# Optimization experiments

Hardware: AMD Instinct MI355X
Metric: run time of the kernel (lower is better)

The kernel has to match this reference:

```python
"""Hybrid bidirectional encoder trunk (DEPTH interleaved layers) applied to two request
groups with the same weights.

Layer i uses token mixer (i mod 2): 0 -> windowed grouped-query attention (+-128 tokens,
per-head sink logit), 1 -> LongNet-style dilated attention with head groups
(window, dilation) = (128,1), (512,4), (2048,16), combined by softmax denominators.
Every layer: x += mixer(rmsnorm(x)); x += swiglu(rmsnorm(x)).
Both mixers use QK-norm and a shared T5 relative-position bias table.

Inputs : x_prompt (BATCH, SEQ, D_MODEL), x_sample (DEC_BATCH, DEC_SEQ, D_MODEL), weights.
Outputs: (y_prompt (BATCH, SEQ, D_MODEL), y_sample (DEC_BATCH, DEC_SEQ, D_MODEL)).
"""
import math
import jax, jax.numpy as jnp
from jax import lax
import numpy as np

D_MODEL = 1024
BATCH = 16
SEQ = 2048
DEPTH = 2
DEC_BATCH = 8
DEC_SEQ = 8192

N_HEADS = 16
N_KV_HEADS = 4
HEAD_DIM = D_MODEL // N_HEADS
Q_WIDTH = N_HEADS * HEAD_DIM
KV_WIDTH = N_KV_HEADS * HEAD_DIM
QKV_WIDTH = Q_WIDTH + 2 * KV_WIDTH
A_HALF_WINDOW = 128
A_BLOCK = 128
DILATED_GROUPS = ((128, 1), (512, 4), (2048, 16))
B_BLOCK = 64
NUM_BUCKETS = 32
MAX_DISTANCE = 1024
D_FF = ((8 * D_MODEL // 3 + 255) // 256) * 256
N_A_LAYERS = (DEPTH + 1) // 2
N_B_LAYERS = DEPTH // 2
EPS = 1e-6
NEG = -1e30


def rms_norm(x, g):
    xf = x.astype(jnp.float32)
    y = xf * lax.rsqrt(jnp.mean(xf * xf, axis=-1, keepdims=True) + EPS)
    return (y * g.astype(jnp.float32)).astype(x.dtype)


def t5_buckets(rel):
    """Bidirectional T5 bucketing of integer offsets rel = key_pos - query_pos (numpy, static)."""
    nb = NUM_BUCKETS // 2
    max_exact = nb // 2
    n = np.abs(rel)
    large = max_exact + (np.log(np.maximum(n, 1) / max_exact)
                         / math.log(MAX_DISTANCE / max_exact) * (nb - max_exact)).astype(np.int32)
    large = np.minimum(large, nb - 1)
    return ((rel > 0).astype(np.int32) * nb + np.where(n < max_exact, n, large)).astype(np.int32)


def relative_bias(rel_table, blk, dil):
    """Bias (H, blk, 3*blk) for a query block against its 3-block key window; token offset = dil * step offset."""
    qi = np.arange(blk)[:, None]
    kj = np.arange(3 * blk)[None, :]
    buckets = t5_buckets(dil * (kj - blk - qi))
    return jnp.take(rel_table, jnp.asarray(buckets), axis=0).transpose(2, 0, 1).astype(jnp.float32)


def banded_attention(q, k, v, bias, blk, half_window, sink):
    """Windowed GQA |i-j| <= half_window, in banded blocks of blk queries vs 3*blk keys.
    q (N, L, H, Dh); k, v (N, L, G, Dh); bias (H, blk, 3blk); sink (H,) or None.
    Returns o (N, L, H, Dh) float32 and log softmax denominator lse (N, L, H) float32."""
    N, L, H, Dh = q.shape
    G = k.shape[2]
    R = H // G
    nb = -(-L // blk)
    pad = nb * blk - L
    qp = jnp.pad(q, ((0, 0), (0, pad), (0, 0), (0, 0)))
    kp = jnp.pad(k, ((0, 0), (blk, blk + pad), (0, 0), (0, 0)))
    vp = jnp.pad(v, ((0, 0), (blk, blk + pad), (0, 0), (0, 0)))
    rel = np.arange(3 * blk)[None, :] - blk - np.arange(blk)[:, None]
    band = jnp.asarray(np.abs(rel) <= half_window)
    bias_g = bias.reshape(G, R, blk, 3 * blk)
    scale = Dh ** -0.5

    def one_block(n):
        start = n * blk
        qb = lax.dynamic_slice_in_dim(qp, start, blk, axis=1).reshape(N, blk, G, R, Dh).astype(jnp.float32)
        kb = lax.dynamic_slice_in_dim(kp, start, 3 * blk, axis=1).astype(jnp.float32)
        vb = lax.dynamic_slice_in_dim(vp, start, 3 * blk, axis=1).astype(jnp.float32)
        kpos = start - blk + jnp.arange(3 * blk)
        valid = jnp.logical_and(band, ((kpos >= 0) & (kpos < L))[None, :])
        s = jnp.einsum('nqgrd,nkgd->ngrqk', qb, kb) * scale + bias_g
        s = jnp.where(valid, s, NEG)
        lse = jax.nn.logsumexp(s, axis=-1)
        if sink is not None:
            lse = jnp.logaddexp(lse, sink.astype(jnp.float32).reshape(G, R)[None, :, :, None])
        p = jnp.exp(s - lse[..., None])
        o = jnp.einsum('ngrqk,nkgd->nqgrd', p, vb).reshape(N, blk, H, Dh)
        return o, lse.transpose(0, 3, 1, 2).reshape(N, blk, H)

    o, lse = lax.map(one_block, jnp.arange(nb))
    o = jnp.moveaxis(o, 0, 1).reshape(N, nb * blk, H, Dh)[:, :L]
    lse = jnp.moveaxis(lse, 0, 1).reshape(N, nb * blk, H)[:, :L]
    return o, lse


def split_heads(qkv_g, Bn, S):
    q = qkv_g[..., :Q_WIDTH].reshape(Bn, S, N_HEADS, HEAD_DIM)
    k = qkv_g[..., Q_WIDTH:Q_WIDTH + KV_WIDTH].reshape(Bn, S, N_KV_HEADS, HEAD_DIM)
    v = qkv_g[..., Q_WIDTH + KV_WIDTH:].reshape(Bn, S, N_KV_HEADS, HEAD_DIM)
    return q, k, v


def mixer_windowed(h, w_qkv, q_gain, k_gain, sink, w_o, rel_table):
    Bn, S, _ = h.shape
    q, k, v = split_heads(h @ w_qkv, Bn, S)
    q = rms_norm(q, q_gain)
    k = rms_norm(k, k_gain)
    bias = relative_bias(rel_table, A_BLOCK, 1)
    o, _ = banded_attention(q, k, v, bias, A_BLOCK, A_HALF_WINDOW, sink)
    return o.astype(h.dtype).reshape(Bn, S, Q_WIDTH) @ w_o


def mixer_dilated(h, w_qkv, q_gain, k_gain, w_o, rel_table):
    Bn, S, _ = h.shape
    qkv = h @ w_qkv
    outs, lses = [], []
    for gi, (window, dil) in enumerate(DILATED_GROUPS):
        q, k, v = split_heads(qkv[..., gi * QKV_WIDTH:(gi + 1) * QKV_WIDTH], Bn, S)
        q = rms_norm(q, q_gain[gi])
        k = rms_norm(k, k_gain[gi])
        Ls = S // dil
        fold = lambda t: t.reshape(Bn, Ls, dil, t.shape[2], HEAD_DIM).swapaxes(1, 2).reshape(Bn * dil, Ls, t.shape[2], HEAD_DIM)
        bias = relative_bias(rel_table, B_BLOCK, dil)
        o, lse = banded_attention(fold(q), fold(k), fold(v), bias, B_BLOCK, window // (2 * dil), None)
        outs.append(o.reshape(Bn, dil, Ls, N_HEADS, HEAD_DIM).swapaxes(1, 2).reshape(Bn, S, N_HEADS, HEAD_DIM))
        lses.append(lse.reshape(Bn, dil, Ls, N_HEADS).swapaxes(1, 2).reshape(Bn, S, N_HEADS))
    wts = jax.nn.softmax(jnp.stack(lses), axis=0)
    o = jnp.einsum('gbsh,gbshd->bshd', wts, jnp.stack(outs))
    return o.astype(h.dtype).reshape(Bn, S, Q_WIDTH) @ w_o


def swiglu(h, w_gate_up, w_down):
    gu = h @ w_gate_up
    return (jax.nn.silu(gu[..., :D_FF]) * gu[..., D_FF:]) @ w_down


def trunk(x, rel_table, norm_attn, norm_ffn, a_w_qkv, a_q_gain, a_k_gain, a_sink, a_w_o,
          b_w_qkv, b_q_gain, b_k_gain, b_w_o, ffn_w_gate_up, ffn_w_down):
    for i in range(DEPTH):
        h = rms_norm(x, norm_attn[i])
        j = i // 2
        if i % 2 == 0:
            x = x + mixer_windowed(h, a_w_qkv[j], a_q_gain[j], a_k_gain[j], a_sink[j], a_w_o[j], rel_table)
        else:
            x = x + mixer_dilated(h, b_w_qkv[j], b_q_gain[j], b_k_gain[j], b_w_o[j], rel_table)
        x = x + swiglu(rms_norm(x, norm_ffn[i]), ffn_w_gate_up[i], ffn_w_down[i])
    return x


def setup_inputs(seed: int = 0) -> dict:
    key = jax.random.key(seed)
    ks = jax.random.split(key, 16)
    f32 = jnp.float32
    nrm = lambda k, shape, s: jax.random.normal(k, shape, f32) * s
    n_grp = len(DILATED_GROUPS)
    return {
        "x_prompt": nrm(ks[0], (BATCH, SEQ, D_MODEL), 1.0),
        "x_sample": nrm(ks[1], (DEC_BATCH, DEC_SEQ, D_MODEL), 1.0),
        "rel_table": nrm(ks[2], (NUM_BUCKETS, N_HEADS), 0.5),
        "norm_attn": 1.0 + nrm(ks[3], (DEPTH, D_MODEL), 0.02),
        "norm_ffn": 1.0 + nrm(ks[4], (DEPTH, D_MODEL), 0.02),
        "a_w_qkv": nrm(ks[5], (N_A_LAYERS, D_MODEL, QKV_WIDTH), D_MODEL ** -0.5),
        "a_q_gain": 1.0 + nrm(ks[6], (N_A_LAYERS, HEAD_DIM), 0.02),
        "a_k_gain": 1.0 + nrm(ks[7], (N_A_LAYERS, HEAD_DIM), 0.02),
        "a_sink": nrm(ks[8], (N_A_LAYERS, N_HEADS), 1.0),
        "a_w_o": nrm(ks[9], (N_A_LAYERS, Q_WIDTH, D_MODEL), Q_WIDTH ** -0.5),
        "b_w_qkv": nrm(ks[10], (N_B_LAYERS, D_MODEL, n_grp * QKV_WIDTH), D_MODEL ** -0.5),
        "b_q_gain": 1.0 + nrm(ks[11], (N_B_LAYERS, n_grp, HEAD_DIM), 0.02),
        "b_k_gain": 1.0 + nrm(ks[12], (N_B_LAYERS, n_grp, HEAD_DIM), 0.02),
        "b_w_o": nrm(ks[13], (N_B_LAYERS, Q_WIDTH, D_MODEL), Q_WIDTH ** -0.5),
        "ffn_w_gate_up": nrm(ks[14], (DEPTH, D_MODEL, 2 * D_FF), D_MODEL ** -0.5),
        "ffn_w_down": nrm(ks[15], (DEPTH, D_FF, D_MODEL), D_FF ** -0.5),
    }


def reference(x_prompt, x_sample, rel_table, norm_attn, norm_ffn, a_w_qkv, a_q_gain, a_k_gain,
              a_sink, a_w_o, b_w_qkv, b_q_gain, b_k_gain, b_w_o, ffn_w_gate_up, ffn_w_down):
    y_prompt = trunk(x_prompt, rel_table, norm_attn, norm_ffn, a_w_qkv, a_q_gain, a_k_gain, a_sink, a_w_o,
                     b_w_qkv, b_q_gain, b_k_gain, b_w_o, ffn_w_gate_up, ffn_w_down)
    y_sample = trunk(x_sample, rel_table, norm_attn, norm_ffn, a_w_qkv, a_q_gain, a_k_gain, a_sink, a_w_o,
                     b_w_qkv, b_q_gain, b_k_gain, b_w_o, ffn_w_gate_up, ffn_w_down)
    return (y_prompt, y_sample)
```

## Files before the change

### kernel.hip

```cpp
#include <hip/hip_runtime.h>
#include <hip/hip_cooperative_groups.h>
#include <cstdio>
#include <cstdint>
namespace cg = cooperative_groups;
namespace pg8 {
#define PG8_LAS __attribute__((address_space(3)))
typedef unsigned short bf16_t;
typedef short bf16x8 __attribute__((ext_vector_type(8)));
typedef float f32x4 __attribute__((ext_vector_type(4)));
typedef unsigned u32x4 __attribute__((ext_vector_type(4)));
constexpr int BM = 256, BK = 64, HALF = 128, HTB = HALF * BK * 2  , STAGE_BYTES = 8 * HTB, NXCD = 8, WGM = 8;

__host__ __device__ __forceinline__ int lds_byte(int r, int c) { const int st = (r >> 4) * 2 + (c >> 5), rr = r & 15, cc = c & 31, ob = rr * 64 + cc * 2; return st * 1024 + (ob ^ (((ob >> 9) & 1) << 5)); }
__host__ __device__ __forceinline__ void stage_rc(int b, int& R, int& C) { const int st = b / 1024, sb = b % 1024, swz = sb ^ (((sb >> 9) & 1) << 5); R = (st >> 1) * 16 + swz / 64; C = (st & 1) * 32 + (swz % 64) / 2; }
__host__ __device__ __forceinline__ int perm32(int rho) { const int n = rho >> 4, i = rho & 15; return 8 * (i >> 2) + 4 * n + (i & 3); }

struct Unit { int pm, pn; };
struct Gemm { const bf16_t* A; const bf16_t* Bt; int M, N, K; };

struct StaticOrder {
    int nM, nN, nwg, G, c;
    __host__ __device__ void init(int M, int N, int G_, int c_) { nM = M / BM; nN = N / BM; nwg = nM * nN; G = G_; c = c_; }
    __host__ __device__ bool next(int i, Unit& u) const {
        const long L = (long)i * G + c; if (L >= nwg) return false;
        int wgid = (int)L; { const int q = nwg / NXCD, r = nwg % NXCD, xcd = wgid % NXCD, off = wgid / NXCD; wgid = (xcd < r ? xcd * (q + 1) : r * (q + 1) + (xcd - r) * q) + off; }
        const int nig = WGM * nN, gid = wgid / nig, fm = gid * WGM, gsz = (nM - fm) < WGM ? (nM - fm) : WGM;
        u.pm = fm + ((wgid % nig) % gsz); u.pn = (wgid % nig) / gsz; return true;
    }
    __device__ __forceinline__ void a_ready(const Unit&) const {}
    __device__ __forceinline__ void done(const Unit&) const {}
};

typedef __bf16 bf16x2_hw __attribute__((ext_vector_type(2)));
typedef float f32x2_hw __attribute__((ext_vector_type(2)));
__device__ __forceinline__ unsigned cvt_pk_bf16(float lo, float hi) { f32x2_hw v = {lo, hi}; bf16x2_hw b = __builtin_convertvector(v, bf16x2_hw); return __builtin_bit_cast(unsigned, b); }

struct EpiBf16 {
    static constexpr bool PERM = true, AFTER_DRAIN = false;
    bf16_t* O; int ldc; int dsh; int split;
    __device__ __forceinline__ void operator()(const f32x4 (&acc)[2][2][4][2], const Unit& u, int wr, int wc, int fr, int fq) const {
        const int row0 = u.pm * BM + wr * 64 + fr; const int col0 = u.pn * BM + wc * 32 + 8 * fq;
        const int lsh = (u.pm * BM < split) ? 11 : 13, lmask = (1 << lsh) - 1;
#pragma unroll
        for (int ai = 0; ai < 2; ++ai)
#pragma unroll
            for (int m = 0; m < 4; ++m) { const int row = row0 + ai * HALF + m * 16, rs = row - split, pos = rs & lmask;
                const int orow = dsh ? (row - pos) + ((pos & ((1 << dsh) - 1)) << (lsh - dsh)) + (pos >> dsh) : row;
                bf16_t* rowp = O + (size_t)orow * ldc + col0;
#pragma unroll
                for (int bj = 0; bj < 2; ++bj) { const f32x4 v0 = acc[ai][bj][m][0], v1 = acc[ai][bj][m][1];
                    u32x4 w; w.x = cvt_pk_bf16(v0[0], v0[1]); w.y = cvt_pk_bf16(v0[2], v0[3]); w.z = cvt_pk_bf16(v1[0], v1[1]); w.w = cvt_pk_bf16(v1[2], v1[3]);
                    *(u32x4*)(rowp + bj * HALF) = w; } }
    }
};
struct EpiSwiglu {
    static constexpr bool PERM = true, AFTER_DRAIN = false;
    bf16_t* O; int ldc;
    __device__ __forceinline__ static float act(float g, float up) { return g * up * __builtin_amdgcn_rcpf(1.0f + __builtin_amdgcn_exp2f(-1.44269504089f * g)); }
    __device__ __forceinline__ void operator()(const f32x4 (&acc)[2][2][4][2], const Unit& u, int wr, int wc, int fr, int fq) const {
        const int row0 = u.pm * BM + wr * 64 + fr; const int col0 = u.pn * HALF + wc * 32 + 8 * fq;
#pragma unroll
        for (int ai = 0; ai < 2; ++ai)
#pragma unroll
            for (int m = 0; m < 4; ++m) { bf16_t* rowp = O + (size_t)(row0 + ai * HALF + m * 16) * ldc + col0;
                const f32x4 g0 = acc[ai][0][m][0], g1 = acc[ai][0][m][1], u0 = acc[ai][1][m][0], u1 = acc[ai][1][m][1];
                u32x4 w; w.x = cvt_pk_bf16(act(g0[0], u0[0]), act(g0[1], u0[1])); w.y = cvt_pk_bf16(act(g0[2], u0[2]), act(g0[3], u0[3]));
                w.z = cvt_pk_bf16(act(g1[0], u1[0]), act(g1[1], u1[1])); w.w = cvt_pk_bf16(act(g1[2], u1[2]), act(g1[3], u1[3]));
                *(u32x4*)rowp = w; }
    }
};
struct EpiResid {
    static constexpr bool PERM = true, AFTER_DRAIN = false;
    const float* base0; const float* base1; int split; float* out; int ldc;
    __device__ __forceinline__ void operator()(const f32x4 (&acc)[2][2][4][2], const Unit& u, int wr, int wc, int fr, int fq) const {
        const int row0 = u.pm * BM + wr * 64 + fr; const int col0 = u.pn * BM + wc * 32 + 8 * fq;
        const float* bb = (u.pm * BM < split) ? base0 : base1 - (size_t)split * ldc;
#pragma unroll
        for (int ai = 0; ai < 2; ++ai)
#pragma unroll
            for (int m = 0; m < 4; ++m) { const size_t off = (size_t)(row0 + ai * HALF + m * 16) * ldc + col0;
#pragma unroll
                for (int bj = 0; bj < 2; ++bj) {
                    const f32x4 b0 = *(const f32x4*)(bb + off + bj * HALF), b1 = *(const f32x4*)(bb + off + bj * HALF + 4);
                    *(f32x4*)(out + off + bj * HALF) = b0 + acc[ai][bj][m][0]; *(f32x4*)(out + off + bj * HALF + 4) = b1 + acc[ai][bj][m][1]; } }
    }
};


template <class Epi, class Sched, bool ALIGN_EPI = false, bool SP2 = false>
__device__ __forceinline__ void gemm_phase(PG8_LAS unsigned char* lds, const Gemm g, const Sched& S, const Epi& E, const int tid) {
    const int wid = __builtin_amdgcn_readfirstlane(tid >> 6), lane = tid & 63, wr = wid >> 2, wc = wid & 3, fr = lane & 15, fq = lane >> 4;
    const int K = g.K, nt = K / BK;
    unsigned voffA[2], voffB[2];
#pragma unroll
    for (int i = 0; i < 2; ++i) { int R, C; stage_rc(tid * 16 + i * 8192, R, C); const int Rb = Epi::PERM ? ((R & ~31) + perm32(R & 31)) : R;
        voffA[i] = (unsigned)(R * K + C) * 2u; voffB[i] = (unsigned)(Rb * K + C) * 2u; }
    const size_t kstep = (size_t)(BK * 2);
    const size_t hstep = (size_t)HALF * K * 2;
    const size_t tstep = 2 * hstep;
    const unsigned ldsw = (unsigned)wid * 1024u;
    const int aoff = lds_byte(wr * 64 + fr, fq * 8), boff = lds_byte(wc * 32 + fr, fq * 8);
#define PG8_SA(b, h) (((b) * 2 + (h)) * HTB)
#define PG8_SB(b, h) ((4 + (b) * 2 + (h)) * HTB)
#define PG8_STAGE(bufoff, gbase, voff) do { _Pragma("unroll") for (int _i = 0; _i < 2; ++_i) \
        __builtin_amdgcn_global_load_lds((const unsigned*)((const char*)(gbase) + (voff)[_i]), (PG8_LAS unsigned*)(lds + (bufoff) + ldsw + _i * 8192), 16, 0, 0); } while (0)
#define PG8_LDA(dst, b, h) do { _Pragma("unroll") for (int m = 0; m < 4; ++m) _Pragma("unroll") for (int k = 0; k < 2; ++k) dst[m][k] = *(const PG8_LAS bf16x8*)(lds + PG8_SA(b, h) + aoff + m * 2048 + k * 1024); } while (0)
#define PG8_LDB(dst, b, h) do { _Pragma("unroll") for (int n = 0; n < 2; ++n) _Pragma("unroll") for (int k = 0; k < 2; ++k) dst[n][k] = *(const PG8_LAS bf16x8*)(lds + PG8_SB(b, h) + boff + n * 2048 + k * 1024); } while (0)
#define PG8_MMA(ai, bj, At, Bt) do { __builtin_amdgcn_s_setprio(1); _Pragma("unroll") for (int m = 0; m < 4; ++m) _Pragma("unroll") for (int n = 0; n < 2; ++n) _Pragma("unroll") for (int k = 0; k < 2; ++k) \
        acc[ai][bj][m][n] = __builtin_amdgcn_mfma_f32_16x16x32_bf16(Bt[n][k], At[m][k], acc[ai][bj][m][n], 0, 0, 0); __builtin_amdgcn_s_setprio(0); } while (0)
#define PG8_WAIT_V(n) asm volatile("s_waitcnt vmcnt(" #n ")" ::: "memory")
#define PG8_WAIT_L(n) asm volatile("s_waitcnt lgkmcnt(" #n ")" ::: "memory")
#define PG8_BAR __builtin_amdgcn_s_barrier()
#define PG8_SCHED __builtin_amdgcn_sched_barrier(0)
    Unit cur, nxt; int ui = 0;
    if (!S.next(0, cur)) return;
    f32x4 acc[2][2][4][2];
#pragma unroll
    for (int a = 0; a < 2; ++a)
#pragma unroll
        for (int b = 0; b < 2; ++b)
#pragma unroll
            for (int m = 0; m < 4; ++m)
#pragma unroll
                for (int n = 0; n < 2; ++n) acc[a][b][m][n] = (f32x4){0.f, 0.f, 0.f, 0.f};
    bf16x8 At[4][2], B0[2][2], B1[2][2];
    const char* cA = (const char*)g.A + (size_t)cur.pm * tstep; const char* cB = (const char*)g.Bt + (size_t)cur.pn * tstep;
    S.a_ready(cur);
    if constexpr (SP2) {
        PG8_STAGE(PG8_SB(0, 0), cB, voffB); PG8_STAGE(PG8_SB(0, 1), cB + hstep, voffB); PG8_STAGE(PG8_SA(0, 0), cA, voffA); PG8_STAGE(PG8_SA(0, 1), cA + hstep, voffA);
        if (wr == 1) PG8_BAR;
        PG8_WAIT_V(2); PG8_BAR;
        PG8_STAGE(PG8_SB(1, 0), cB + kstep, voffB); PG8_STAGE(PG8_SA(1, 0), cA + kstep, voffA); PG8_STAGE(PG8_SB(1, 1), cB + hstep + kstep, voffB);
        PG8_WAIT_V(6); PG8_BAR;
    } else {
        PG8_STAGE(PG8_SB(0, 0), cB, voffB); PG8_STAGE(PG8_SA(0, 0), cA, voffA); PG8_STAGE(PG8_SB(0, 1), cB + hstep, voffB); PG8_STAGE(PG8_SA(0, 1), cA + hstep, voffA);
        if (wr == 1) PG8_BAR;
        PG8_WAIT_V(4); PG8_BAR;
        PG8_STAGE(PG8_SB(1, 0), cB + kstep, voffB); PG8_STAGE(PG8_SA(1, 0), cA + kstep, voffA); PG8_STAGE(PG8_SB(1, 1), cB + hstep + kstep, voffB);
        PG8_WAIT_V(6); PG8_BAR;
    }
    for (;;) {
        const bool has_next = S.next(ui + 1, nxt);
        const char* nA = has_next ? (const char*)g.A + (size_t)nxt.pm * tstep : cA; const char* nB = has_next ? (const char*)g.Bt + (size_t)nxt.pn * tstep : cB;
        for (int t = 0; t < nt; t += 2) {
            const bool last = (t == nt - 2);
            const char* a1 = cA + (size_t)(t + 1) * kstep;
            const char* a2 = last ? nA : cA + (size_t)(t + 2) * kstep; const char* b2 = last ? nB : cB + (size_t)(t + 2) * kstep;
            const char* a3 = a2 + kstep; const char* b3 = b2 + kstep;
            if (last && has_next) S.a_ready(nxt);
            if constexpr (SP2) {
            PG8_LDB(B0, 0, 0); PG8_LDB(B1, 0, 1); PG8_SCHED; PG8_LDA(At, 0, 0); PG8_STAGE(PG8_SA(1, 1), a1 + hstep, voffA);
            PG8_WAIT_V(8); PG8_WAIT_L(0); PG8_BAR; PG8_MMA(0, 0, At, B0); PG8_MMA(0, 1, At, B1); PG8_BAR; PG8_SCHED;
            PG8_LDA(At, 0, 1); PG8_STAGE(PG8_SB(0, 0), b2, voffB); PG8_STAGE(PG8_SB(0, 1), b2 + hstep, voffB); PG8_STAGE(PG8_SA(0, 0), a2, voffA);
            PG8_WAIT_V(8); PG8_WAIT_L(0); PG8_BAR; PG8_MMA(1, 0, At, B0); PG8_MMA(1, 1, At, B1); PG8_BAR; PG8_SCHED;
            PG8_LDB(B0, 1, 0); PG8_LDB(B1, 1, 1); PG8_SCHED; PG8_LDA(At, 1, 0); PG8_STAGE(PG8_SA(0, 1), a2 + hstep, voffA);
            PG8_WAIT_V(8); PG8_WAIT_L(0); PG8_BAR; PG8_MMA(0, 0, At, B0); PG8_MMA(0, 1, At, B1); PG8_BAR; PG8_SCHED;
            PG8_LDA(At, 1, 1); PG8_STAGE(PG8_SB(1, 0), b3, voffB); PG8_STAGE(PG8_SB(1, 1), b3 + hstep, voffB); PG8_STAGE(PG8_SA(1, 0), a3, voffA);
            PG8_WAIT_V(8); PG8_WAIT_L(0); PG8_BAR; PG8_MMA(1, 0, At, B0); PG8_MMA(1, 1, At, B1); PG8_BAR; PG8_SCHED;
            } else {
            PG8_LDB(B0, 0, 0); PG8_SCHED; PG8_LDA(At, 0, 0); PG8_STAGE(PG8_SA(1, 1), a1 + hstep, voffA);
            PG8_WAIT_L(8); PG8_BAR; PG8_WAIT_L(0); PG8_MMA(0, 0, At, B0); PG8_BAR; PG8_SCHED;
            PG8_LDB(B1, 0, 1); PG8_STAGE(PG8_SB(0, 0), b2, voffB);
            PG8_BAR; PG8_WAIT_L(0); PG8_MMA(0, 1, At, B1); PG8_BAR;
            PG8_LDA(At, 0, 1); PG8_STAGE(PG8_SA(0, 0), a2, voffA);
            PG8_BAR; PG8_WAIT_L(0); PG8_MMA(1, 0, At, B0); PG8_BAR; PG8_SCHED;
            PG8_STAGE(PG8_SB(0, 1), b2 + hstep, voffB);
            PG8_WAIT_V(6); PG8_BAR; PG8_MMA(1, 1, At, B1); PG8_BAR;
            PG8_LDB(B0, 1, 0); PG8_SCHED; PG8_LDA(At, 1, 0); PG8_STAGE(PG8_SA(0, 1), a2 + hstep, voffA);
            PG8_WAIT_L(8); PG8_BAR; PG8_WAIT_L(0); PG8_MMA(0, 0, At, B0); PG8_BAR; PG8_SCHED;
            PG8_LDB(B1, 1, 1); PG8_STAGE(PG8_SB(1, 0), b3, voffB);
            PG8_BAR; PG8_WAIT_L(0); PG8_MMA(0, 1, At, B1); PG8_BAR;
            PG8_LDA(At, 1, 1); PG8_STAGE(PG8_SA(1, 0), a3, voffA);
            PG8_BAR; PG8_WAIT_L(0); PG8_MMA(1, 0, At, B0); PG8_BAR; PG8_SCHED;
            PG8_STAGE(PG8_SB(1, 1), b3 + hstep, voffB);
            PG8_WAIT_V(6); PG8_BAR; PG8_MMA(1, 1, At, B1); PG8_BAR;
            }
        }
        if constexpr (ALIGN_EPI) { if (wr == 0) PG8_BAR; }
        if constexpr (!Epi::AFTER_DRAIN) { E(acc, cur, wr, wc, fr, fq); S.done(cur); }
        if (!has_next) break;
#pragma unroll
        for (int a = 0; a < 2; ++a)
#pragma unroll
            for (int b = 0; b < 2; ++b)
#pragma unroll
                for (int m = 0; m < 4; ++m)
#pragma unroll
                    for (int n = 0; n < 2; ++n) acc[a][b][m][n] = (f32x4){0.f, 0.f, 0.f, 0.f};
        cur = nxt; cA = nA; cB = nB; ++ui;
        if constexpr (ALIGN_EPI) { if (wr == 1) PG8_BAR; }
    }
    PG8_WAIT_V(0);
    if constexpr (!ALIGN_EPI) { if (wr == 0) PG8_BAR; }
    PG8_BAR;
    if constexpr (Epi::AFTER_DRAIN) { E.fused(acc, cur, wr, wc, fr, fq, lds, wid, lane); S.done(cur); }
#undef PG8_SA
#undef PG8_SB
#undef PG8_STAGE
#undef PG8_LDA
#undef PG8_LDB
#undef PG8_MMA
#undef PG8_WAIT_V
#undef PG8_WAIT_L
#undef PG8_BAR
#undef PG8_SCHED
}
}

constexpr int NWAVES = 8;
constexpr int D = 1024, DFF = 2816, NQKV = 1536;
constexpr int ROWS_P = 16 * 2048, ROWS_S = 8 * 8192, M = ROWS_P + ROWS_S;
constexpr float EPS = 1e-6f, LOG2E = 1.44269504089f;
#ifndef MK_SINGLE
#define MK_SINGLE 1
#endif
constexpr int NPHASES = 18;
#ifndef PROBE_DIAG
#define PROBE_DIAG 0
#endif
#ifndef REPEAT_N
#define REPEAT_N 4
#endif
#ifndef REPEAT_MASK
#define REPEAT_MASK 0
#endif

constexpr size_t MiB = 1u << 20;
constexpr size_t WS_WQKVA = 2 * MiB;
constexpr size_t WS_WOA   = 5 * MiB;
constexpr size_t WS_WQKVB = 7 * MiB;
constexpr size_t WS_WOB   = 16 * MiB;
constexpr size_t WS_WGU   = 18 * MiB;
constexpr size_t WS_WDN   = 40 * MiB;
constexpr size_t WS_H     = 64 * MiB;
constexpr size_t WS_QKV   = 256 * MiB;
constexpr size_t WS_O0    = 544 * MiB;
constexpr size_t WS_O1    = 736 * MiB;
constexpr size_t WS_LSE   = 928 * MiB;
constexpr size_t WS_ACT   = 256 * MiB;
constexpr size_t WS_END   = 944 * MiB;
static_assert(WS_ACT + (size_t)M * DFF * 2 <= WS_LSE && WS_LSE + (size_t)2 * M * 16 * 4 <= WS_END, "ws map");

constexpr int LDS_BYTES = 147456;

#define LAS __attribute__((address_space(3)))
typedef unsigned short bf16;
typedef float f32x4 __attribute__((ext_vector_type(4)));
typedef float f32x16 __attribute__((ext_vector_type(16)));
typedef short bf16x8 __attribute__((ext_vector_type(8)));
typedef short s16x4 __attribute__((ext_vector_type(4)));
typedef unsigned u32x4 __attribute__((ext_vector_type(4)));
typedef unsigned u32x2 __attribute__((ext_vector_type(2)));
using pg8::cvt_pk_bf16;
__device__ __forceinline__ float bf2f(short s) { return __builtin_bit_cast(float, (unsigned)(unsigned short)s << 16); }
__device__ __forceinline__ float wave_sum(float v) {
#pragma unroll
    for (int o = 1; o < 64; o <<= 1) v += __shfl_xor(v, o);
    return v;
}

struct Args { const float* in[16]; float* out; unsigned char* ws; int ph_lo, ph_hi; };

__device__ __forceinline__ void transpose_item(const float* W, int K, int N, bf16* WT, int k0, int n0, int drow0, LAS float* scr, int lane) {
#pragma unroll 8
    for (int i = 0; i < 32; ++i) { const int kk = 2 * i + (lane >> 5); scr[kk * 33 + (lane & 31)] = W[(size_t)(k0 + kk) * N + n0 + (lane & 31)]; }
    asm volatile("s_waitcnt lgkmcnt(0)" ::: "memory");
    const int c = lane & 7;
#pragma unroll
    for (int j = 0; j < 4; ++j) { const int n = (lane >> 3) + 8 * j; const LAS float* s = scr + (8 * c) * 33 + n;
        u32x4 o; o.x = cvt_pk_bf16(s[0 * 33], s[1 * 33]); o.y = cvt_pk_bf16(s[2 * 33], s[3 * 33]); o.z = cvt_pk_bf16(s[4 * 33], s[5 * 33]); o.w = cvt_pk_bf16(s[6 * 33], s[7 * 33]);
        *(u32x4*)(WT + (size_t)(drow0 + n) * K + k0 + 8 * c) = o; }
    asm volatile("s_waitcnt lgkmcnt(0)" ::: "memory");
}
__device__ __forceinline__ void prologue_weights(const Args& a, LAS unsigned char* lds, int gw, int NGW, int wave, int lane) {
    LAS float* scr = (LAS float*)(lds + wave * 16384);
    unsigned char* ws = a.ws;
    constexpr int I_QA = 16 * 48, I_O = 16 * 32, I_QB = 16 * 144, I_GU = 16 * 176, I_DN = 44 * 32;
    constexpr int NITEMS = I_QA + I_O + I_QB + I_O + 2 * I_GU + 2 * I_DN;
    for (int it = gw; it < NITEMS; it += NGW) {
        int r = it;
        if (r < I_QA) { transpose_item(a.in[5], D, NQKV, (bf16*)(ws + WS_WQKVA), 64 * (r / 48), 32 * (r % 48), 32 * (r % 48), scr, lane); continue; } r -= I_QA;
        if (r < I_O)  { transpose_item(a.in[9], D, D, (bf16*)(ws + WS_WOA), 64 * (r / 32), 32 * (r % 32), 32 * (r % 32), scr, lane); continue; } r -= I_O;
        if (r < I_QB) { transpose_item(a.in[10], D, 3 * NQKV, (bf16*)(ws + WS_WQKVB), 64 * (r / 144), 32 * (r % 144), 32 * (r % 144), scr, lane); continue; } r -= I_QB;
        if (r < I_O)  { transpose_item(a.in[13], D, D, (bf16*)(ws + WS_WOB), 64 * (r / 32), 32 * (r % 32), 32 * (r % 32), scr, lane); continue; } r -= I_O;
        if (r < 2 * I_GU) { const int l = r / I_GU; r -= l * I_GU; const int n0 = 32 * (r % 176); const int f = n0 < DFF ? n0 : n0 - DFF;
            const int drow = 256 * (f / 128) + (n0 < DFF ? 0 : 128) + (f % 128);
            transpose_item(a.in[14] + (size_t)l * D * 2 * DFF, D, 2 * DFF, (bf16*)(ws + WS_WGU) + (size_t)l * 2 * DFF * D, 64 * (r / 176), n0, drow, scr, lane); continue; } r -= 2 * I_GU;
        { const int l = r / I_DN; r -= l * I_DN;
            transpose_item(a.in[15] + (size_t)l * DFF * D, DFF, D, (bf16*)(ws + WS_WDN) + (size_t)l * D * DFF, 64 * (r / 32), 32 * (r % 32), 32 * (r % 32), scr, lane); }
    }
}
__device__ __forceinline__ void norm_phase(const float* x0, const float* x1, const float* g, bf16* H, int gw, int NGW, int lane) {
    f32x4 gv[4];
#pragma unroll
    for (int j = 0; j < 4; ++j) gv[j] = *(const f32x4*)(g + 4 * lane + 256 * j);
    for (int m = gw; m < M; m += NGW) {
        const float* xr = (m < ROWS_P) ? x0 + (size_t)m * D : x1 + (size_t)(m - ROWS_P) * D;
        f32x4 v[4]; float s = 0.f;
#pragma unroll
        for (int j = 0; j < 4; ++j) { v[j] = *(const f32x4*)(xr + 4 * lane + 256 * j); s += (v[j].x * v[j].x + v[j].y * v[j].y) + (v[j].z * v[j].z + v[j].w * v[j].w); }
        const float rstd = 1.0f / sqrtf(wave_sum(s) * (1.0f / D) + EPS);
        bf16* orow = H + (size_t)m * D + 4 * lane;
#pragma unroll
        for (int j = 0; j < 4; ++j) { const f32x4 t = v[j] * rstd * gv[j]; u32x2 o; o.x = cvt_pk_bf16(t.x, t.y); o.y = cvt_pk_bf16(t.z, t.w); *(u32x2*)(orow + 256 * j) = o; }
    }
}

__device__ __forceinline__ float xhalf_max(float m) { auto rr = __builtin_amdgcn_permlane32_swap(__builtin_bit_cast(unsigned, m), __builtin_bit_cast(unsigned, m), false, false); return fmaxf(__builtin_bit_cast(float, rr[0]), __builtin_bit_cast(float, rr[1])); }
__device__ __forceinline__ float xhalf_sum(float m) { auto rr = __builtin_amdgcn_permlane32_swap(__builtin_bit_cast(unsigned, m), __builtin_bit_cast(unsigned, m), false, false); return __builtin_bit_cast(float, rr[0]) + __builtin_bit_cast(float, rr[1]); }
struct AttU { int kvh, rowp, rown, Ls, t0; };
__device__ __forceinline__ AttU att_decode(int kvh, int tile, int dsh) {
    AttU a; a.kvh = kvh; int seq_row0, lsh, tin;
    if (tile < 512) { seq_row0 = (tile >> 5) * 2048; lsh = 11; tin = tile & 31; }
    else { const int t2 = tile - 512; seq_row0 = ROWS_P + (t2 >> 7) * 8192; lsh = 13; tin = t2 & 127; }
    const int tsh = lsh - dsh - 6, r = tin >> tsh; a.Ls = 1 << (lsh - dsh); a.rown = seq_row0 + r; a.rowp = seq_row0 + r * a.Ls; a.t0 = (tin & ((1 << tsh) - 1)) * 64; return a;
}
__device__ __forceinline__ bool att_unit(int i, int G, int bid, int& kvh, int& tile) {
    constexpr int NT = 16 * 32 + 8 * 128;
    if (G == 256) { const int xcd = bid & 7; kvh = xcd & 3; tile = (2 * i + (xcd >> 2)) * 32 + (bid >> 3); return tile < NT; }
    const int u = bid + i * G; kvh = u & 3; tile = u >> 2; return tile < NT;
}
template <int HW, int MODE, int DIAG = 0>
__device__ __forceinline__ void attn_phase(LAS unsigned char* lds, const bf16* __restrict__ QKV, bf16* O, const bf16* P1, float* LSEw, const float* LSE0, const float* LSE1,
                                           int dsh, const float* gq, const float* gk, const float* sink, const float* rel_table, int G, int bid, const int tid) {
    constexpr int NK = 64 + 2 * HW, KST = 144, VST = NK * 2 + 8, TBN = 2 * HW + 64, NPASS = NK / 64;
    constexpr int NVIT = NK * 2, NVI = (NVIT + 511) / 512;
    constexpr int KS_OFF = 0, VT_OFF = NK * KST, TB_OFF = VT_OFF + 64 * VST, GQ_OFF = TB_OFF + 16 * TBN * 4;
    static_assert(GQ_OFF + 256 + 16 <= 131072, "attention LDS");
    const int lane = tid & 63, w = __builtin_amdgcn_readfirstlane(tid >> 6), hh = w >> 1, half = w & 1;
    const int ql = lane & 31, g2 = lane >> 5;
    const int skk = tid >> 3, sdc = tid & 7;
    float gkr[8];
#pragma unroll
    for (int i = 0; i < 8; ++i) gkr[i] = gk[sdc * 8 + i];
    LAS float* Tb = (LAS float*)(lds + TB_OFF);
    LAS float* Gq = (LAS float*)(lds + GQ_OFF);
    LAS float* Sh = (LAS float*)(lds + GQ_OFF + 256);
    if (tid < 64) Gq[tid] = gq[tid] * (0.125f * LOG2E);
    int tb_kvh = -1;
    bf16x8 kraw[NPASS], vraw[NVI][4], qr[4];
#define ATT_LOADS(au) do { \
        const bf16* base_ = QKV + (size_t)(au).rowp * NQKV; \
          \
        _Pragma("unroll") for (int p = 0; p < NPASS; ++p) { int t = (au).t0 - HW + p * 64 + skk; t = t < 0 ? 0 : (t >= (au).Ls ? (au).Ls - 1 : t); \
            kraw[p] = *(const bf16x8*)(base_ + (size_t)t * NQKV + D + (au).kvh * 64 + sdc * 8); } \
        _Pragma("unroll") for (int iv = 0; iv < NVI; ++iv) { const int it = tid + 512 * iv, kg = (it < NVIT ? it : tid) >> 3; \
            _Pragma("unroll") for (int jj = 0; jj < 4; ++jj) { int t = (au).t0 - HW + 4 * kg + jj; t = t < 0 ? 0 : (t >= (au).Ls ? (au).Ls - 1 : t); \
                vraw[iv][jj] = *(const bf16x8*)(base_ + (size_t)t * NQKV + D + 256 + (au).kvh * 64 + sdc * 8); } } \
        { const bf16* qp_ = base_ + (size_t)((au).t0 + 32 * half + ql) * NQKV + ((au).kvh * 4 + hh) * 64 + 8 * g2; \
            _Pragma("unroll") for (int ks = 0; ks < 4; ++ks) qr[ks] = *(const bf16x8*)(qp_ + 16 * ks); } \
    } while (0)
    int ui = 0, ukvh, utile;
    bool have = att_unit(0, G, bid, ukvh, utile);
    AttU cu = att_decode(have ? ukvh : 0, have ? utile : 0, dsh);
    ATT_LOADS(cu);
    for (; have; ++ui) {
        const int kvh = cu.kvh, t0 = cu.t0, Ls = cu.Ls;
        const int h = kvh * 4 + hh;
        const int rowq = cu.rown + ((t0 + 32 * half + ql) << dsh);
        if (kvh != tb_kvh) {
            float gqm = 0.f, gkm = 0.f;
            for (int i = 0; i < 64; ++i) { gqm = fmaxf(gqm, fabsf(gq[i])); gkm = fmaxf(gkm, fabsf(gk[i])); }
            float sh[4];
#pragma unroll
            for (int hq = 0; hq < 4; ++hq) { float bm = -1e30f; for (int b = 0; b < 32; ++b) bm = fmaxf(bm, rel_table[b * 16 + kvh * 4 + hq]); sh[hq] = (8.0f * gqm * gkm + bm) * LOG2E; }
            if (tid < 4) Sh[tid] = tid == 0 ? sh[0] : tid == 1 ? sh[1] : tid == 2 ? sh[2] : sh[3];
            for (int e = tid; e < 16 * TBN; e += NWAVES * 64) {
                const int hq = e / (4 * TBN), b4 = (e / TBN) & 3, j = e % TBN, idx = j + 3 - b4, rel = idx - 31 - HW; float v = -1e30f;
                if (rel >= -HW && rel <= HW) { const int off = rel * (1 << dsh), n = off < 0 ? -off : off;
                    int b = n < 8 ? n : (n < 15 ? 8 : n < 27 ? 9 : n < 50 ? 10 : n < 91 ? 11 : n < 166 ? 12 : n < 305 ? 13 : n < 559 ? 14 : 15);
                    b += off > 0 ? 16 : 0; v = rel_table[b * 16 + kvh * 4 + hq] * LOG2E - (hq == 0 ? sh[0] : hq == 1 ? sh[1] : hq == 2 ? sh[2] : sh[3]); }
                Tb[e] = v; }
            tb_kvh = kvh;
        }
        if (DIAG >= 3) { _Pragma("unroll") for (int p = 0; p < NPASS; ++p) asm volatile("" :: "v"(kraw[p])); _Pragma("unroll") for (int iv = 0; iv < NVI; ++iv) _Pragma("unroll") for (int jj = 0; jj < 4; ++jj) asm volatile("" :: "v"(vraw[iv][jj])); }
        if (DIAG < 3)
#pragma unroll
        for (int p = 0; p < NPASS; ++p) {
            const int kk = p * 64 + skk; float f[8]; float ss = 0.f;
#pragma unroll
            for (int j = 0; j < 8; ++j) { f[j] = bf2f(kraw[p][j]); ss += f[j] * f[j]; }
            ss += __shfl_xor(ss, 1); ss += __shfl_xor(ss, 2); ss += __shfl_xor(ss, 4);
            const float rs = 1.0f / sqrtf(ss * (1.0f / 64.0f) + EPS);
            u32x4 pk; pk.x = cvt_pk_bf16(f[0] * rs * gkr[0], f[1] * rs * gkr[1]); pk.y = cvt_pk_bf16(f[2] * rs * gkr[2], f[3] * rs * gkr[3]);
            pk.z = cvt_pk_bf16(f[4] * rs * gkr[4], f[5] * rs * gkr[5]); pk.w = cvt_pk_bf16(f[6] * rs * gkr[6], f[7] * rs * gkr[7]);
            *(LAS u32x4*)(lds + KS_OFF + kk * KST + sdc * 16) = pk;
        }
        if (DIAG < 3)
#pragma unroll
        for (int iv = 0; iv < NVI; ++iv) { const int it = tid + 512 * iv, kg = it >> 3;
            if (it < NVIT) {
#pragma unroll
                for (int j = 0; j < 8; ++j) { const s16x4 t4 = {vraw[iv][0][j], vraw[iv][1][j], vraw[iv][2][j], vraw[iv][3][j]};
                    *(LAS s16x4*)(lds + VT_OFF + (sdc * 8 + j) * VST + kg * 8) = t4; } } }
        __syncthreads();
        bf16x8 qf[4];
        {
            float ss = 0.f;
#pragma unroll
            for (int ks = 0; ks < 4; ++ks)
#pragma unroll
                for (int j = 0; j < 8; ++j) { const float f = bf2f(qr[ks][j]); ss += f * f; }
            ss += __shfl_xor(ss, 32);
            const float rs = 1.0f / sqrtf(ss * (1.0f / 64.0f) + EPS);
#pragma unroll
            for (int ks = 0; ks < 4; ++ks) { const f32x4 ga = *(const LAS f32x4*)(Gq + 16 * ks + 8 * g2), gb = *(const LAS f32x4*)(Gq + 16 * ks + 8 * g2 + 4); u32x4 pk;
                pk.x = cvt_pk_bf16(bf2f(qr[ks][0]) * rs * ga[0], bf2f(qr[ks][1]) * rs * ga[1]); pk.y = cvt_pk_bf16(bf2f(qr[ks][2]) * rs * ga[2], bf2f(qr[ks][3]) * rs * ga[3]);
                pk.z = cvt_pk_bf16(bf2f(qr[ks][4]) * rs * gb[0], bf2f(qr[ks][5]) * rs * gb[1]); pk.w = cvt_pk_bf16(bf2f(qr[ks][6]) * rs * gb[2], bf2f(qr[ks][7]) * rs * gb[3]);
                qf[ks] = __builtin_bit_cast(bf16x8, pk); }
        }
        { int nk, nt; have = att_unit(ui + 1, G, bid, nk, nt); if (have) cu = att_decode(nk, nt, dsh); ATT_LOADS(cu); }
        f32x16 o0, o1;
#pragma unroll
        for (int i = 0; i < 16; ++i) { o0[i] = 0.f; o1[i] = 0.f; }
        float lsum = 0.f; const float mrun = Sh[hh];
        int c_lo = half, c_hi = half + HW / 16;
        { const int lo2 = (HW - t0 + 31) >> 5, hi2 = ((Ls + HW - t0) >> 5) - 1; c_lo = lo2 > c_lo ? lo2 : c_lo; c_hi = hi2 < c_hi ? hi2 : c_hi; }
        if (DIAG >= 2) c_hi = c_lo - 1;
        const LAS unsigned char* kbase = lds + KS_OFF + ql * KST + 16 * g2;
        const LAS float* tbase = Tb + (hh * 4 + (ql & 3)) * TBN + 28 - (ql & ~3) + 4 * g2 - 32 * half;
        const LAS unsigned char* vbase = lds + VT_OFF + ql * VST + 8 * g2;
        bf16x8 ka[4];
#pragma unroll
        for (int ks = 0; ks < 4; ++ks) ka[ks] = *(const LAS bf16x8*)(kbase + c_lo * 32 * KST + 32 * ks);
        for (int c = c_lo; c <= c_hi; ++c) {
            f32x4 bz[4]; s16x4 vf[2][4]; bf16x8 kn[4];
#pragma unroll
            for (int q4 = 0; q4 < 4; ++q4) bz[q4] = *(const LAS f32x4*)(tbase + 32 * c + 8 * q4);
            const int cn = c < c_hi ? c + 1 : c;
#pragma unroll
            for (int ks = 0; ks < 4; ++ks) kn[ks] = *(const LAS bf16x8*)(kbase + cn * 32 * KST + 32 * ks);
#pragma unroll
            for (int mt = 0; mt < 2; ++mt)
#pragma unroll
                for (int j = 0; j < 4; ++j) vf[mt][j] = *(const LAS s16x4*)(vbase + mt * 32 * VST + c * 64 + 16 * j);
            __builtin_amdgcn_sched_barrier(0);
            f32x16 s;
#pragma unroll
            for (int i = 0; i < 16; ++i) s[i] = 0.f;
#pragma unroll
            for (int ks = 0; ks < 4; ++ks) s = __builtin_amdgcn_mfma_f32_32x32x16_bf16(ka[ks], qf[ks], s, 0, 0, 0);
#pragma unroll
            for (int i = 0; i < 16; ++i) { s[i] = __builtin_amdgcn_exp2f(s[i] + bz[i >> 2][i & 3]); lsum += s[i]; }
            u32x4 pa, pb;
            pa.x = cvt_pk_bf16(s[0], s[1]); pa.y = cvt_pk_bf16(s[2], s[3]); pa.z = cvt_pk_bf16(s[4], s[5]); pa.w = cvt_pk_bf16(s[6], s[7]);
            pb.x = cvt_pk_bf16(s[8], s[9]); pb.y = cvt_pk_bf16(s[10], s[11]); pb.z = cvt_pk_bf16(s[12], s[13]); pb.w = cvt_pk_bf16(s[14], s[15]);
            const bf16x8 p0 = __builtin_bit_cast(bf16x8, pa), p1 = __builtin_bit_cast(bf16x8, pb);
            o0 = __builtin_amdgcn_mfma_f32_32x32x16_bf16(__builtin_shufflevector(vf[0][0], vf[0][1], 0, 1, 2, 3, 4, 5, 6, 7), p0, o0, 0, 0, 0);
            o1 = __builtin_amdgcn_mfma_f32_32x32x16_bf16(__builtin_shufflevector(vf[1][0], vf[1][1], 0, 1, 2, 3, 4, 5, 6, 7), p0, o1, 0, 0, 0);
            o0 = __builtin_amdgcn_mfma_f32_32x32x16_bf16(__builtin_shufflevector(vf[0][2], vf[0][3], 0, 1, 2, 3, 4, 5, 6, 7), p1, o0, 0, 0, 0);
            o1 = __builtin_amdgcn_mfma_f32_32x32x16_bf16(__builtin_shufflevector(vf[1][2], vf[1][3], 0, 1, 2, 3, 4, 5, 6, 7), p1, o1, 0, 0, 0);
#pragma unroll
            for (int ks = 0; ks < 4; ++ks) ka[ks] = kn[ks];
        }
        lsum += __shfl_xor(lsum, 32);
        if (MODE == 0) lsum += __builtin_amdgcn_exp2f(sink[h] * LOG2E - mrun);
        float f0 = 0.f, f1 = 0.f, f2 = 1.0f / lsum;
        if (MODE == 1 && DIAG == 0) { if (g2 == 0) LSEw[(size_t)rowq * 16 + h] = mrun + __builtin_amdgcn_logf(lsum); }
        if (MODE == 2) {
            const float l2 = mrun + __builtin_amdgcn_logf(lsum), l0 = LSE0[(size_t)rowq * 16 + h], l1 = LSE1[(size_t)rowq * 16 + h];
            const float mm = fmaxf(l2, fmaxf(l0, l1)), w0 = __builtin_amdgcn_exp2f(l0 - mm), w1 = __builtin_amdgcn_exp2f(l1 - mm), w2 = __builtin_amdgcn_exp2f(l2 - mm);
            const float iw = 1.0f / (w0 + w1 + w2); f0 = w0 * iw; f1 = w1 * iw; f2 = w2 * iw / lsum;
        }
        bf16* op = O + (size_t)rowq * D + h * 64 + 4 * g2;
        const bf16* pp = P1 + (size_t)rowq * D + h * 64 + 4 * g2;
#pragma unroll
        for (int mt = 0; mt < 2; ++mt)
#pragma unroll
            for (int q4 = 0; q4 < 4; ++q4) {
                float v[4];
#pragma unroll
                for (int j = 0; j < 4; ++j) v[j] = (mt == 0 ? o0[4 * q4 + j] : o1[4 * q4 + j]) * f2;
                if (MODE == 2) { const s16x4 a = *(const s16x4*)(op + mt * 32 + 8 * q4), b = *(const s16x4*)(pp + mt * 32 + 8 * q4);
#pragma unroll
                    for (int j = 0; j < 4; ++j) v[j] += f0 * bf2f(a[j]) + f1 * bf2f(b[j]); }
                u32x2 o; o.x = cvt_pk_bf16(v[0], v[1]); o.y = cvt_pk_bf16(v[2], v[3]);
                if (DIAG == 0) *(u32x2*)(op + mt * 32 + 8 * q4) = o; else asm volatile("" :: "v"(o));
            }
        __syncthreads();
    }
#undef ATT_LOADS
}


__global__ void __launch_bounds__(NWAVES * 64, 2) fwd_megakernel(Args a) {
    extern __shared__ __attribute__((aligned(16))) unsigned char lds_raw[];
    LAS unsigned char* lds = (LAS unsigned char*)lds_raw;
    cg::grid_group grid = cg::this_grid();
    const int G = gridDim.x, bid = blockIdx.x;
    unsigned char* ws = a.ws;
    bf16* H = (bf16*)(ws + WS_H); bf16* QKV = (bf16*)(ws + WS_QKV); bf16* O0 = (bf16*)(ws + WS_O0); bf16* O1 = (bf16*)(ws + WS_O1); bf16* ACT = (bf16*)(ws + WS_ACT);
    float* LSE0 = (float*)(ws + WS_LSE); float* LSE1 = LSE0 + (size_t)M * 16;
    const float* xin0 = a.in[0]; const float* xin1 = a.in[1]; float* out = a.out;

    for (int ph = a.ph_lo, rep = 0; ph < a.ph_hi;) {
        int tid = threadIdx.x; asm volatile("" : "+v"(tid));
        const int lane = tid & 63, wave = __builtin_amdgcn_readfirstlane(tid >> 6), gw = bid * NWAVES + wave, NGW = G * NWAVES;
        if (ph == 0) { prologue_weights(a, lds, gw, NGW, wave, lane); norm_phase(xin0, xin1, a.in[3], H, gw, NGW, lane); }
        else if (ph == 4 || ph == 7 || ph == 15) {
            const float* g = ph == 4 ? a.in[4] : ph == 7 ? a.in[3] + D : a.in[4] + D;
            norm_phase(out, out + (size_t)ROWS_P * D, g, H, gw, NGW, lane);
        }
        else if (ph == 1 || ph == 8 || ph == 10 || ph == 12) {
            const bf16* Bt = ph == 1 ? (const bf16*)(ws + WS_WQKVA) : (const bf16*)(ws + WS_WQKVB) + (size_t)((ph - 8) >> 1) * NQKV * D;
            pg8::Gemm g{H, Bt, M, NQKV, D}; pg8::StaticOrder S; S.init(M, NQKV, G, bid);
            pg8::EpiBf16 E{QKV, NQKV, ph == 10 ? 2 : ph == 12 ? 4 : 0, ROWS_P};
            pg8::gemm_phase<pg8::EpiBf16, pg8::StaticOrder, true, true>(lds, g, S, E, tid);
        }
        else if (ph == 2) attn_phase<128, 0>(lds, QKV, O0, nullptr, nullptr, nullptr, nullptr, 0, a.in[6], a.in[7], a.in[8], a.in[2], G, bid, tid);
        else if (ph == 9 || ph == 11) {
            const int gi = (ph - 9) >> 1;
#if PROBE_DIAG
            if (rep >= 1) attn_phase<64, 1, PROBE_DIAG>(lds, QKV, gi ? O1 : O0, nullptr, gi ? LSE1 : LSE0, nullptr, nullptr, 2 * gi, a.in[11] + 64 * gi, a.in[12] + 64 * gi, nullptr, a.in[2], G, bid, tid); else
#endif
            attn_phase<64, 1>(lds, QKV, gi ? O1 : O0, nullptr, gi ? LSE1 : LSE0, nullptr, nullptr, 2 * gi, a.in[11] + 64 * gi, a.in[12] + 64 * gi, nullptr, a.in[2], G, bid, tid);
        }
        else if (ph == 13) attn_phase<64, 2>(lds, QKV, O0, O1, nullptr, LSE0, LSE1, 4, a.in[11] + 128, a.in[12] + 128, nullptr, a.in[2], G, bid, tid);
        else if (ph == 3 || ph == 14 || ph == 6 || ph == 17) {
            const bool isdown = (ph == 6 || ph == 17);
            const bf16* A = isdown ? ACT : O0;
            const bf16* Bt = ph == 3 ? (const bf16*)(ws + WS_WOA) : ph == 14 ? (const bf16*)(ws + WS_WOB) : (const bf16*)(ws + WS_WDN) + (size_t)(ph == 17 ? 1 : 0) * D * DFF;
            pg8::Gemm g{A, Bt, M, D, isdown ? DFF : D}; pg8::StaticOrder S; S.init(M, D, G, bid);
            pg8::EpiResid E{ph == 3 ? xin0 : out, ph == 3 ? xin1 : out + (size_t)ROWS_P * D, ROWS_P, out, D};
            pg8::gemm_phase<pg8::EpiResid, pg8::StaticOrder, true, true>(lds, g, S, E, tid);
        }
        else {
            const bf16* Bt = (const bf16*)(ws + WS_WGU) + (size_t)(ph == 16 ? 1 : 0) * 2 * DFF * D;
            pg8::Gemm g{H, Bt, M, 2 * DFF, D}; pg8::StaticOrder S; S.init(M, 2 * DFF, G, bid);
            pg8::EpiSwiglu E{ACT, DFF};
            pg8::gemm_phase<pg8::EpiSwiglu, pg8::StaticOrder, true, true>(lds, g, S, E, tid);
        }
        const bool again = ((REPEAT_MASK >> ph) & 1) && rep < REPEAT_N;
        if (ph + 1 < a.ph_hi || again) grid.sync();
        if (again) ++rep; else { rep = 0; ++ph; }
    }
}

extern "C" void kernel_launch(void* const* d_in, const int* in_sizes, int n_in, void* d_out, int out_size, void* d_ws, size_t ws_size, hipStream_t stream) {
    static int grid = 0;
    if (grid == 0) {
        if (n_in != 16 || out_size != M * D || ws_size < WS_END) { fprintf(stderr, "kernel_launch: unexpected shapes (n_in %d out %d ws %zu)\n", n_in, out_size, ws_size); grid = -1; return; }
        int dev = 0, cus = 0, per_cu = 0;
        hipGetDevice(&dev); hipDeviceGetAttribute(&cus, hipDeviceAttributeMultiprocessorCount, dev);
        if (hipFuncSetAttribute((const void*)fwd_megakernel, hipFuncAttributeMaxDynamicSharedMemorySize, LDS_BYTES) != hipSuccess) { fprintf(stderr, "kernel_launch: hipFuncSetAttribute failed\n"); grid = -1; return; }
        hipOccupancyMaxActiveBlocksPerMultiprocessor(&per_cu, (const void*)fwd_megakernel, NWAVES * 64, LDS_BYTES);
        if (per_cu < 1) { fprintf(stderr, "kernel_launch: occupancy query says %d blocks/CU\n", per_cu); per_cu = 1; }
        (void)hipGetLastError();
        grid = cus;
    }
    if (grid < 0) return;
    Args a{};
    for (int i = 0; i < 16; ++i) a.in[i] = (const float*)d_in[i];
    a.out = (float*)d_out; a.ws = (unsigned char*)d_ws;
#if MK_SINGLE
    a.ph_lo = 0; a.ph_hi = NPHASES;
    void* kargs[] = {&a};
    hipError_t e = hipLaunchCooperativeKernel((const void*)fwd_megakernel, dim3(grid), dim3(NWAVES * 64), kargs, LDS_BYTES, stream);
    if (e != hipSuccess) fprintf(stderr, "kernel_launch: cooperative launch failed: %s (grid %d)\n", hipGetErrorString(e), grid);
#else
    for (int ph = 0; ph < NPHASES; ++ph) { a.ph_lo = ph; a.ph_hi = ph + 1; hipLaunchKernelGGL(fwd_megakernel, dim3(grid), dim3(NWAVES * 64), LDS_BYTES, stream, a); }
#endif
}
```

Baseline: 6.663 ms.

## Fuse RMSNorm into residual GEMM epilogues with deferred row-scale

The standalone RMSNorm phases (4, 7, 15) are removed. The residual-add epilogue now writes the gain-scaled bf16 activations unnormalized and atomically accumulates per-row sums of squares. The following GEMM epilogue (QKV or gate/up) then applies the rsqrt row scale to its accumulators, which is valid because the scale is per row and linear. This cuts a full read/write pass and possibly grid syncs per norm. In exchange it adds float atomics, changes rounding since unnormalized values are stored in bf16, and the skipped phases may still hit grid.sync.

```diff
diff --git a/kernel.hip b/kernel.hip
--- a/kernel.hip
+++ b/kernel.hip
@@ -38,6 +38,7 @@
 struct EpiBf16 {
     static constexpr bool PERM = true, AFTER_DRAIN = false;
     bf16_t* O; int ldc; int dsh; int split;
+    const float* rss;
     __device__ __forceinline__ void operator()(const f32x4 (&acc)[2][2][4][2], const Unit& u, int wr, int wc, int fr, int fq) const {
         const int row0 = u.pm * BM + wr * 64 + fr; const int col0 = u.pn * BM + wc * 32 + 8 * fq;
         const int lsh = (u.pm * BM < split) ? 11 : 13, lmask = (1 << lsh) - 1;
@@ -47,23 +48,25 @@
             for (int m = 0; m < 4; ++m) { const int row = row0 + ai * HALF + m * 16, rs = row - split, pos = rs & lmask;
                 const int orow = dsh ? (row - pos) + ((pos & ((1 << dsh) - 1)) << (lsh - dsh)) + (pos >> dsh) : row;
                 bf16_t* rowp = O + (size_t)orow * ldc + col0;
-#pragma unroll
-                for (int bj = 0; bj < 2; ++bj) { const f32x4 v0 = acc[ai][bj][m][0], v1 = acc[ai][bj][m][1];
+                const float rstd = rss ? 1.0f / sqrtf(rss[row] * (1.0f / 1024.0f) + 1e-6f) : 1.0f;
+#pragma unroll
+                for (int bj = 0; bj < 2; ++bj) { const f32x4 v0 = acc[ai][bj][m][0] * rstd, v1 = acc[ai][bj][m][1] * rstd;
                     u32x4 w; w.x = cvt_pk_bf16(v0[0], v0[1]); w.y = cvt_pk_bf16(v0[2], v0[3]); w.z = cvt_pk_bf16(v1[0], v1[1]); w.w = cvt_pk_bf16(v1[2], v1[3]);
                     *(u32x4*)(rowp + bj * HALF) = w; } }
     }
 };
 struct EpiSwiglu {
     static constexpr bool PERM = true, AFTER_DRAIN = false;
-    bf16_t* O; int ldc;
+    bf16_t* O; int ldc; const float* rss;
     __device__ __forceinline__ static float act(float g, float up) { return g * up * __builtin_amdgcn_rcpf(1.0f + __builtin_amdgcn_exp2f(-1.44269504089f * g)); }
     __device__ __forceinline__ void operator()(const f32x4 (&acc)[2][2][4][2], const Unit& u, int wr, int wc, int fr, int fq) const {
         const int row0 = u.pm * BM + wr * 64 + fr; const int col0 = u.pn * HALF + wc * 32 + 8 * fq;
 #pragma unroll
         for (int ai = 0; ai < 2; ++ai)
 #pragma unroll
-            for (int m = 0; m < 4; ++m) { bf16_t* rowp = O + (size_t)(row0 + ai * HALF + m * 16) * ldc + col0;
-                const f32x4 g0 = acc[ai][0][m][0], g1 = acc[ai][0][m][1], u0 = acc[ai][1][m][0], u1 = acc[ai][1][m][1];
+            for (int m = 0; m < 4; ++m) { const int row = row0 + ai * HALF + m * 16; bf16_t* rowp = O + (size_t)row * ldc + col0;
+                const float rstd = rss ? 1.0f / sqrtf(rss[row] * (1.0f / 1024.0f) + 1e-6f) : 1.0f;
+                const f32x4 g0 = acc[ai][0][m][0] * rstd, g1 = acc[ai][0][m][1] * rstd, u0 = acc[ai][1][m][0] * rstd, u1 = acc[ai][1][m][1] * rstd;
                 u32x4 w; w.x = cvt_pk_bf16(act(g0[0], u0[0]), act(g0[1], u0[1])); w.y = cvt_pk_bf16(act(g0[2], u0[2]), act(g0[3], u0[3]));
                 w.z = cvt_pk_bf16(act(g1[0], u1[0]), act(g1[1], u1[1])); w.w = cvt_pk_bf16(act(g1[2], u1[2]), act(g1[3], u1[3]));
                 *(u32x4*)rowp = w; }
@@ -72,17 +75,28 @@
 struct EpiResid {
     static constexpr bool PERM = true, AFTER_DRAIN = false;
     const float* base0; const float* base1; int split; float* out; int ldc;
+    bf16_t* Hn; const float* gn; float* rss;
     __device__ __forceinline__ void operator()(const f32x4 (&acc)[2][2][4][2], const Unit& u, int wr, int wc, int fr, int fq) const {
         const int row0 = u.pm * BM + wr * 64 + fr; const int col0 = u.pn * BM + wc * 32 + 8 * fq;
         const float* bb = (u.pm * BM < split) ? base0 : base1 - (size_t)split * ldc;
+        f32x4 gv[2][2];
+        if (Hn) {
+#pragma unroll
+            for (int bj = 0; bj < 2; ++bj) { gv[bj][0] = *(const f32x4*)(gn + col0 + bj * HALF); gv[bj][1] = *(const f32x4*)(gn + col0 + bj * HALF + 4); } }
 #pragma unroll
         for (int ai = 0; ai < 2; ++ai)
 #pragma unroll
-            for (int m = 0; m < 4; ++m) { const size_t off = (size_t)(row0 + ai * HALF + m * 16) * ldc + col0;
+            for (int m = 0; m < 4; ++m) { const int row = row0 + ai * HALF + m * 16; const size_t off = (size_t)row * ldc + col0; float ssq = 0.f;
 #pragma unroll
                 for (int bj = 0; bj < 2; ++bj) {
                     const f32x4 b0 = *(const f32x4*)(bb + off + bj * HALF), b1 = *(const f32x4*)(bb + off + bj * HALF + 4);
-                    *(f32x4*)(out + off + bj * HALF) = b0 + acc[ai][bj][m][0]; *(f32x4*)(out + off + bj * HALF + 4) = b1 + acc[ai][bj][m][1]; } }
+                    const f32x4 v0 = b0 + acc[ai][bj][m][0], v1 = b1 + acc[ai][bj][m][1];
+                    *(f32x4*)(out + off + bj * HALF) = v0; *(f32x4*)(out + off + bj * HALF + 4) = v1;
+                    if (Hn) { const f32x4 h0 = v0 * gv[bj][0], h1 = v1 * gv[bj][1];
+                        u32x4 w; w.x = cvt_pk_bf16(h0[0], h0[1]); w.y = cvt_pk_bf16(h0[2], h0[3]); w.z = cvt_pk_bf16(h1[0], h1[1]); w.w = cvt_pk_bf16(h1[2], h1[3]);
+                        *(u32x4*)(Hn + off + bj * HALF) = w;
+                        ssq += (v0[0] * v0[0] + v0[1] * v0[1]) + (v0[2] * v0[2] + v0[3] * v0[3]) + (v1[0] * v1[0] + v1[1] * v1[1]) + (v1[2] * v1[2] + v1[3] * v1[3]); } }
+                if (Hn) { ssq += __shfl_xor(ssq, 16); ssq += __shfl_xor(ssq, 32); if (fq == 0) unsafeAtomicAdd(rss + row, ssq); } }
     }
 };
 
@@ -238,6 +252,7 @@
 constexpr size_t WS_O1    = 736 * MiB;
 constexpr size_t WS_LSE   = 928 * MiB;
 constexpr size_t WS_ACT   = 256 * MiB;
+constexpr size_t WS_RSS   = 940 * MiB;
 constexpr size_t WS_END   = 944 * MiB;
 static_assert(WS_ACT + (size_t)M * DFF * 2 <= WS_LSE && WS_LSE + (size_t)2 * M * 16 * 4 <= WS_END, "ws map");
 
@@ -492,19 +507,18 @@
     bf16* H = (bf16*)(ws + WS_H); bf16* QKV = (bf16*)(ws + WS_QKV); bf16* O0 = (bf16*)(ws + WS_O0); bf16* O1 = (bf16*)(ws + WS_O1); bf16* ACT = (bf16*)(ws + WS_ACT);
     float* LSE0 = (float*)(ws + WS_LSE); float* LSE1 = LSE0 + (size_t)M * 16;
     const float* xin0 = a.in[0]; const float* xin1 = a.in[1]; float* out = a.out;
+    float* RSS = (float*)(ws + WS_RSS);
 
     for (int ph = a.ph_lo, rep = 0; ph < a.ph_hi;) {
         int tid = threadIdx.x; asm volatile("" : "+v"(tid));
         const int lane = tid & 63, wave = __builtin_amdgcn_readfirstlane(tid >> 6), gw = bid * NWAVES + wave, NGW = G * NWAVES;
-        if (ph == 0) { prologue_weights(a, lds, gw, NGW, wave, lane); norm_phase(xin0, xin1, a.in[3], H, gw, NGW, lane); }
-        else if (ph == 4 || ph == 7 || ph == 15) {
-            const float* g = ph == 4 ? a.in[4] : ph == 7 ? a.in[3] + D : a.in[4] + D;
-            norm_phase(out, out + (size_t)ROWS_P * D, g, H, gw, NGW, lane);
-        }
+        if (ph == 0) { for (int i = gw * 64 + lane; i < 3 * M; i += NGW * 64) RSS[i] = 0.f;
+            prologue_weights(a, lds, gw, NGW, wave, lane); norm_phase(xin0, xin1, a.in[3], H, gw, NGW, lane); }
+        else if (ph == 4 || ph == 7 || ph == 15) { ++ph; continue; }
         else if (ph == 1 || ph == 8 || ph == 10 || ph == 12) {
             const bf16* Bt = ph == 1 ? (const bf16*)(ws + WS_WQKVA) : (const bf16*)(ws + WS_WQKVB) + (size_t)((ph - 8) >> 1) * NQKV * D;
             pg8::Gemm g{H, Bt, M, NQKV, D}; pg8::StaticOrder S; S.init(M, NQKV, G, bid);
-            pg8::EpiBf16 E{QKV, NQKV, ph == 10 ? 2 : ph == 12 ? 4 : 0, ROWS_P};
+            pg8::EpiBf16 E{QKV, NQKV, ph == 10 ? 2 : ph == 12 ? 4 : 0, ROWS_P, ph == 1 ? nullptr : RSS + M};
             pg8::gemm_phase<pg8::EpiBf16, pg8::StaticOrder, true, true>(lds, g, S, E, tid);
         }
         else if (ph == 2) attn_phase<128, 0>(lds, QKV, O0, nullptr, nullptr, nullptr, nullptr, 0, a.in[6], a.in[7], a.in[8], a.in[2], G, bid, tid);
@@ -521,13 +535,14 @@
             const bf16* A = isdown ? ACT : O0;
             const bf16* Bt = ph == 3 ? (const bf16*)(ws + WS_WOA) : ph == 14 ? (const bf16*)(ws + WS_WOB) : (const bf16*)(ws + WS_WDN) + (size_t)(ph == 17 ? 1 : 0) * D * DFF;
             pg8::Gemm g{A, Bt, M, D, isdown ? DFF : D}; pg8::StaticOrder S; S.init(M, D, G, bid);
-            pg8::EpiResid E{ph == 3 ? xin0 : out, ph == 3 ? xin1 : out + (size_t)ROWS_P * D, ROWS_P, out, D};
+            const float* gn = ph == 3 ? a.in[4] : ph == 6 ? a.in[3] + D : a.in[4] + D; const int rk = ph == 3 ? 0 : ph == 6 ? 1 : 2;
+            pg8::EpiResid E{ph == 3 ? xin0 : out, ph == 3 ? xin1 : out + (size_t)ROWS_P * D, ROWS_P, out, D, ph == 17 ? nullptr : H, gn, RSS + (size_t)rk * M};
             pg8::gemm_phase<pg8::EpiResid, pg8::StaticOrder, true, true>(lds, g, S, E, tid);
         }
         else {
             const bf16* Bt = (const bf16*)(ws + WS_WGU) + (size_t)(ph == 16 ? 1 : 0) * 2 * DFF * D;
             pg8::Gemm g{H, Bt, M, 2 * DFF, D}; pg8::StaticOrder S; S.init(M, 2 * DFF, G, bid);
-            pg8::EpiSwiglu E{ACT, DFF};
+            pg8::EpiSwiglu E{ACT, DFF, RSS + (size_t)(ph == 16 ? 2 : 0) * M};
             pg8::gemm_phase<pg8::EpiSwiglu, pg8::StaticOrder, true, true>(lds, g, S, E, tid);
         }
         const bool again = ((REPEAT_MASK >> ph) & 1) && rep < REPEAT_N;
```

Result: no change. 6.657 ms (-0.1%).
